# Performance work log

Measured on AMD Instinct MI355X. Metric: run time of the kernel, lower is better.

## Reference

```python
"""Hybrid streaming-encoder trunk: DEPTH layers of a macaron hybrid block.

Each layer (pre-RMSNorm, plain residual adds):
  x = x + 1/2 * SwiGLU_1(RMSNorm(x))
  h = RMSNorm(x); z = h @ w_in   (single combined projection, columns partitioned)
     head group A (16 channel blocks, width 1024): Griffin recurrent branch
        gelu(gate) * RG-LRU(causal depthwise conv4(x_branch))
     head group B (8 heads x 128, width 1024): chunked attention, chunk 64,
        each chunk attends to itself + previous 8 chunks (gathered 9-chunk band),
        learned per-head relative-position bias on clipped distance
     y = concat(RMSNorm_A(yA), RMSNorm_B(yB)) @ w_out ; x = x + y
  x = x + 1/2 * SwiGLU_2(RMSNorm(x))
Final RMSNorm.

Input x: (BATCH, SEQ, D_MODEL) float32. Output: (BATCH, SEQ, D_MODEL).
Per-layer parameters are stacked along a leading DEPTH axis.
"""
import jax, jax.numpy as jnp
from jax import lax
import numpy as np

D_MODEL = 2048
BATCH = 16
SEQ = 2048
DEPTH = 2

CHUNK = 64
LEFT_CHUNKS = 8
BAND_CHUNKS = LEFT_CHUNKS + 1
D_MIX = D_MODEL
D_LRU = D_MIX // 2
LRU_HEADS = 16
LRU_BLOCK = D_LRU // LRU_HEADS
CONV_WIDTH = 4
LRU_C = 8.0
D_ATT = D_MIX - D_LRU
ATT_HEADS = 8
HEAD_DIM = D_ATT // ATT_HEADS
MAX_REL = 128
N_REL = 2 * MAX_REL + 1
D_FF = 5632
D_IN = 2 * D_LRU + 3 * D_ATT
EPS = 1e-6
NEG_INF = -1e30


def rmsnorm(x, g):
    xf = x.astype(jnp.float32)
    y = xf * lax.rsqrt(jnp.mean(xf * xf, axis=-1, keepdims=True) + EPS)
    return (y * g.astype(jnp.float32)).astype(x.dtype)


def swiglu(h, w_gate, w_up, w_down):
    return (jax.nn.silu(h @ w_gate) * (h @ w_up)) @ w_down


def causal_dwconv(x, w, b):
    s = x.shape[1]
    xp = jnp.pad(x, ((0, 0), (CONV_WIDTH - 1, 0), (0, 0)))
    y = b
    for k in range(CONV_WIDTH):
        y = y + xp[:, k:k + s] * w[k]
    return y


def block_diag_linear(x, w, b):
    bsz, s, _ = x.shape
    xh = x.reshape(bsz, s, LRU_HEADS, LRU_BLOCK)
    return jnp.einsum('bshi,hij->bshj', xh, w).reshape(bsz, s, D_LRU) + b


def _lin_rec_combine(e1, e2):
    a1, b1 = e1
    a2, b2 = e2
    return a1 * a2, a2 * b1 + b2


def rg_lru(x, w_a, b_a, w_x, b_x, lam):
    r = jax.nn.sigmoid(block_diag_linear(x, w_a, b_a)).astype(jnp.float32)
    i = jax.nn.sigmoid(block_diag_linear(x, w_x, b_x)).astype(jnp.float32)
    log_a = -LRU_C * r * jax.nn.softplus(-lam.astype(jnp.float32))
    a = jnp.exp(log_a)
    mult = jnp.sqrt(-jnp.expm1(2.0 * log_a))
    u = mult * i * x.astype(jnp.float32)
    _, h = lax.associative_scan(_lin_rec_combine, (a, u), axis=1)
    return h.astype(x.dtype)


def chunk_attention(q, k, v, rel_table):
    bsz, s, _ = q.shape
    nc = s // CHUNK
    q = q.reshape(bsz, nc, CHUNK, ATT_HEADS, HEAD_DIM)
    k = k.reshape(bsz, nc, CHUNK, ATT_HEADS, HEAD_DIM)
    v = v.reshape(bsz, nc, CHUNK, ATT_HEADS, HEAD_DIM)
    pad = ((0, 0), (LEFT_CHUNKS, 0), (0, 0), (0, 0), (0, 0))
    kp = jnp.pad(k, pad)
    vp = jnp.pad(v, pad)
    band_idx = np.arange(nc)[:, None] + np.arange(BAND_CHUNKS)[None, :]
    nk = BAND_CHUNKS * CHUNK
    kb = kp[:, band_idx].reshape(bsz, nc, nk, ATT_HEADS, HEAD_DIM)
    vb = vp[:, band_idx].reshape(bsz, nc, nk, ATT_HEADS, HEAD_DIM)
    scores = jnp.einsum('bcqhd,bckhd->bhcqk', q, kb).astype(jnp.float32) * (HEAD_DIM ** -0.5)
    key_off = (np.arange(BAND_CHUNKS)[:, None] * CHUNK - LEFT_CHUNKS * CHUNK
               + np.arange(CHUNK)[None, :]).reshape(-1)
    rel = key_off[None, :] - np.arange(CHUNK)[:, None]
    rel_idx = np.clip(rel, -MAX_REL, MAX_REL) + MAX_REL
    bias = rel_table[:, rel_idx].astype(jnp.float32)
    valid = (np.arange(nc)[:, None] - LEFT_CHUNKS + np.arange(BAND_CHUNKS)[None, :]) >= 0
    valid = np.repeat(valid, CHUNK, axis=1)
    scores = scores + bias[None, :, None]
    scores = jnp.where(valid[None, None, :, None, :], scores, NEG_INF)
    p = jax.nn.softmax(scores, axis=-1).astype(v.dtype)
    o = jnp.einsum('bhcqk,bckhd->bcqhd', p, vb)
    return o.reshape(bsz, s, D_ATT)


def setup_inputs(seed: int = 0) -> dict:
    key = jax.random.key(seed)
    ks = jax.random.split(key, 24)
    f32 = jnp.float32

    def nrm(k, shape, fan_in):
        return jax.random.normal(k, shape, f32) * (fan_in ** -0.5)

    def gain(k, shape):
        return 1.0 + 0.02 * jax.random.normal(k, shape, f32)

    u = jax.random.uniform(ks[13], (DEPTH, D_LRU), f32, 0.9, 0.999)
    sig = u ** (1.0 / LRU_C)
    lam = jnp.log(sig) - jnp.log1p(-sig)
    return {
        "x": jax.random.normal(ks[0], (BATCH, SEQ, D_MODEL), f32),
        "ffn1_norm": gain(ks[1], (DEPTH, D_MODEL)),
        "ffn1_w_gate": nrm(ks[2], (DEPTH, D_MODEL, D_FF), D_MODEL),
        "ffn1_w_up": nrm(ks[3], (DEPTH, D_MODEL, D_FF), D_MODEL),
        "ffn1_w_down": nrm(ks[4], (DEPTH, D_FF, D_MODEL), D_FF),
        "mix_norm": gain(ks[5], (DEPTH, D_MODEL)),
        "w_in": nrm(ks[6], (DEPTH, D_MODEL, D_IN), D_MODEL),
        "conv_w": nrm(ks[7], (DEPTH, CONV_WIDTH, D_LRU), CONV_WIDTH),
        "conv_b": 0.01 * jax.random.normal(ks[8], (DEPTH, D_LRU), f32),
        "lru_gate_a_w": nrm(ks[9], (DEPTH, LRU_HEADS, LRU_BLOCK, LRU_BLOCK), LRU_BLOCK),
        "lru_gate_a_b": 0.01 * jax.random.normal(ks[10], (DEPTH, D_LRU), f32),
        "lru_gate_x_w": nrm(ks[11], (DEPTH, LRU_HEADS, LRU_BLOCK, LRU_BLOCK), LRU_BLOCK),
        "lru_gate_x_b": 0.01 * jax.random.normal(ks[12], (DEPTH, D_LRU), f32),
        "lru_lambda": lam,
        "rel_bias": 0.1 * jax.random.normal(ks[14], (DEPTH, ATT_HEADS, N_REL), f32),
        "lru_out_norm": gain(ks[15], (DEPTH, D_LRU)),
        "att_out_norm": gain(ks[16], (DEPTH, D_ATT)),
        "w_out": nrm(ks[17], (DEPTH, D_MIX, D_MODEL), D_MIX),
        "ffn2_norm": gain(ks[18], (DEPTH, D_MODEL)),
        "ffn2_w_gate": nrm(ks[19], (DEPTH, D_MODEL, D_FF), D_MODEL),
        "ffn2_w_up": nrm(ks[20], (DEPTH, D_MODEL, D_FF), D_MODEL),
        "ffn2_w_down": nrm(ks[21], (DEPTH, D_FF, D_MODEL), D_FF),
        "final_norm": gain(ks[22], (D_MODEL,)),
    }


def reference(x, ffn1_norm, ffn1_w_gate, ffn1_w_up, ffn1_w_down, mix_norm, w_in,
              conv_w, conv_b, lru_gate_a_w, lru_gate_a_b, lru_gate_x_w, lru_gate_x_b,
              lru_lambda, rel_bias, lru_out_norm, att_out_norm, w_out,
              ffn2_norm, ffn2_w_gate, ffn2_w_up, ffn2_w_down, final_norm):
    splits = [D_LRU, 2 * D_LRU, 2 * D_LRU + D_ATT, 2 * D_LRU + 2 * D_ATT]
    for l in range(DEPTH):
        h = rmsnorm(x, ffn1_norm[l])
        x = x + 0.5 * swiglu(h, ffn1_w_gate[l], ffn1_w_up[l], ffn1_w_down[l])
        h = rmsnorm(x, mix_norm[l])
        z = h @ w_in[l]
        xl, gl, q, k, v = jnp.split(z, splits, axis=-1)
        xl = causal_dwconv(xl, conv_w[l], conv_b[l])
        y_lru = rg_lru(xl, lru_gate_a_w[l], lru_gate_a_b[l], lru_gate_x_w[l],
                       lru_gate_x_b[l], lru_lambda[l]) * jax.nn.gelu(gl)
        y_att = chunk_attention(q, k, v, rel_bias[l])
        y = jnp.concatenate([rmsnorm(y_lru, lru_out_norm[l]),
                             rmsnorm(y_att, att_out_norm[l])], axis=-1)
        x = x + y @ w_out[l]
        h = rmsnorm(x, ffn2_norm[l])
        x = x + 0.5 * swiglu(h, ffn2_w_gate[l], ffn2_w_up[l], ffn2_w_down[l])
    return rmsnorm(x, final_norm)
```

## Files before the change

### kernel.hip

```cpp
#include <hip/hip_runtime.h>
#include <hip/hip_cooperative_groups.h>
#include <cstdio>
#include <cstdint>
namespace cg = cooperative_groups;

#define LAS __attribute__((address_space(3)))
#define LAUNDER(v) asm volatile("" : "+v"(v))
typedef unsigned short bf16_t;
typedef short bf16x8 __attribute__((ext_vector_type(8)));
typedef float f32x4 __attribute__((ext_vector_type(4)));
typedef float f32x2 __attribute__((ext_vector_type(2)));
typedef unsigned u32x4 __attribute__((ext_vector_type(4)));
typedef unsigned u32x2 __attribute__((ext_vector_type(2)));

constexpr int NB = 16, SEQ = 2048, M = NB * SEQ, D = 2048, FF = 5632, DIN = 5120, DL = 1024, NH = 8, HD = 128, NREL = 257, DEPTH = 2;
constexpr int ZLD = 3072;
constexpr float EPS = 1e-6f;
constexpr float LOG2E = 1.4426950408889634f;

constexpr size_t MiB = 1u << 20;
constexpr size_t SZ_WGU = (size_t)2 * FF * D * 2, SZ_WD = (size_t)D * FF * 2, SZ_WIN = (size_t)DIN * D * 2, SZ_WOUT = (size_t)D * D * 2;
constexpr size_t OFF_WGU1 = 0, OFF_WD1 = OFF_WGU1 + SZ_WGU, OFF_WIN = OFF_WD1 + SZ_WD, OFF_WOUT = OFF_WIN + SZ_WIN, OFF_WGU2 = OFF_WOUT + SZ_WOUT, OFF_WD2 = OFF_WGU2 + SZ_WGU;
constexpr size_t LAYER_W = OFF_WD2 + SZ_WD;
static_assert(LAYER_W == 160 * MiB, "weights per layer");
constexpr size_t WS_BIG = 2 * LAYER_W;
constexpr size_t WS_VT = WS_BIG + (size_t)M * ZLD * 2;
constexpr size_t WS_KH = WS_VT + (size_t)M * 1024 * 2;
constexpr size_t WS_H = WS_BIG + 352 * MiB;
constexpr size_t WS_H2 = WS_H + 128 * MiB;
constexpr size_t WS_SSQ = WS_H2 + 128 * MiB;
constexpr size_t WS_CTL = WS_SSQ + 8 * MiB;
constexpr size_t CTL_BYTES = 16384;
constexpr size_t WS_END = WS_CTL + 1 * MiB;
static_assert((size_t)M * FF * 2 == 352 * MiB, "hidden size");

constexpr int NWAVES = 8, NTHREADS = 512;
constexpr int LDS_BYTES = 147456;

__device__ __forceinline__ unsigned cvt_pk_bf16(float lo, float hi) { unsigned r; asm volatile("v_cvt_pk_bf16_f32 %0, %1, %2" : "=v"(r) : "v"(lo), "v"(hi)); return r; }
__device__ __forceinline__ float bf_lo(unsigned u) { return __uint_as_float(u << 16); }
__device__ __forceinline__ float bf_hi(unsigned u) { return __uint_as_float(u & 0xffff0000u); }
__device__ __forceinline__ float fast_exp2(float x) { return __builtin_amdgcn_exp2f(x); }
__device__ __forceinline__ float fast_rcp(float x) { return __builtin_amdgcn_rcpf(x); }
__device__ __forceinline__ float sigmoidf_(float x) { return fast_rcp(1.0f + fast_exp2(-LOG2E * x)); }

namespace pg8 {
// ... 20 lines not shown


constexpr int LDS_RS = 131072 + 1024, LDS_RSPM = 131072 + 2048 + 64, LDS_SSP = 131072 + 4096;
__device__ __forceinline__ void rs_panel(LAS unsigned char* lds, const float* ssq, int pm) {
    volatile LAS int* pmL = (volatile LAS int*)(lds + LDS_RSPM); LAS float* rsL = (LAS float*)(lds + LDS_RS);
    if (pmL[0] != pm) {
        asm volatile("s_waitcnt lgkmcnt(0)" ::: "memory"); __builtin_amdgcn_s_barrier();
        const int t = threadIdx.x;
        if (t < 256) { const f32x4* pp = (const f32x4*)(ssq + (size_t)(pm * 256 + t) * 8); const f32x4 pa = pp[0], pb = pp[1];
            rsL[t] = __builtin_amdgcn_rsqf((((pa.x + pa.y) + (pa.z + pa.w)) + ((pb.x + pb.y) + (pb.z + pb.w))) * (1.0f / D) + EPS); }
        if (t == 0) pmL[0] = pm;
        asm volatile("s_waitcnt vmcnt(0) lgkmcnt(0)" ::: "memory"); __builtin_amdgcn_s_barrier();
    }
}
struct EpiSwiGLU {
    static constexpr bool PERM = true, AFTER_DRAIN = false;
    bf16_t* O; int ldc; const float* ssq; LAS unsigned char* lds;
    __device__ __forceinline__ void operator()(const f32x4 (&acc)[2][2][4][2], const Unit& u, int wr, int wc, int fr, int fq) const {
        rs_panel(lds, ssq, u.pm);
        const LAS float* rsL = (const LAS float*)(lds + LDS_RS) + wr * 64 + fr;
        const int row0 = u.pm * BM + wr * 64 + fr; const int col0 = u.pn * HALF + wc * 32 + 8 * fq;
#pragma unroll
        for (int ai = 0; ai < 2; ++ai)
#pragma unroll
            for (int m = 0; m < 4; ++m) {
                bf16_t* rowp = O + (size_t)(row0 + ai * HALF + m * 16) * ldc + col0;
                const float rs = rsL[ai * HALF + m * 16];
                float v[8];
#pragma unroll
                for (int n = 0; n < 2; ++n)
#pragma unroll
                    for (int i = 0; i < 4; ++i) { const float g = acc[ai][0][m][n][i] * rs, up = acc[ai][1][m][n][i] * rs; v[n * 4 + i] = g * sigmoidf_(g) * up; }
                u32x4 w; w.x = cvt_pk_bf16(v[0], v[1]); w.y = cvt_pk_bf16(v[2], v[3]); w.z = cvt_pk_bf16(v[4], v[5]); w.w = cvt_pk_bf16(v[6], v[7]);
                *(u32x4*)rowp = w;
            }
    }
};
template <bool HALFSC> struct EpiResid {
    static constexpr bool PERM = false, AFTER_DRAIN = false;
    bf16_t* xb; float* ssq_part; LAS unsigned char* lds;
    __device__ __forceinline__ void operator()(const f32x4 (&acc)[2][2][4][2], const Unit& u, int wr, int wc, int fr, int fq) const {
        const float scale_ = HALFSC ? 0.5f : 1.0f; bf16_t* const xb_ = xb; float* const ssq_ = ssq_part;
        LAS float* pl = (LAS float*)(lds + LDS_SSP);
        const int col0 = u.pn * BM + wc * 32 + 4 * fq;
        const size_t base = (size_t)(u.pm * BM + wr * 64 + fr) * D + col0;
        u32x2 r[2][2][2][2];
#define ER_LOAD(buf, bb) do { _Pragma("unroll") for (int mm = 0; mm < 2; ++mm) _Pragma("unroll") for (int bj = 0; bj < 2; ++bj) _Pragma("unroll") for (int n = 0; n < 2; ++n) \
            r[buf][mm][bj][n] = *(const u32x2*)(xb_ + base + (size_t)(((bb) >> 1) * HALF + (((bb) & 1) * 2 + mm) * 16) * D + bj * HALF + n * 16); } while (0)
        ER_LOAD(0, 0);
#pragma unroll
        for (int bb = 0; bb < 4; ++bb) {
            if (bb < 3) ER_LOAD((bb + 1) & 1, bb + 1);
            const int ai = bb >> 1;
#pragma unroll
// ... 3 lines not shown
#pragma unroll
                    for (int n = 0; n < 2; ++n) { const u32x2 rr = r[bb & 1][mm][bj][n]; const f32x4 a = acc[ai][bj][m][n];
                        const float o0 = bf_lo(rr.x) + a.x * scale_, o1 = bf_hi(rr.x) + a.y * scale_, o2 = bf_lo(rr.y) + a.z * scale_, o3 = bf_hi(rr.y) + a.w * scale_;
                        u32x2 w; w.x = cvt_pk_bf16(o0, o1); w.y = cvt_pk_bf16(o2, o3); *(u32x2*)(xb_ + off + bj * HALF + n * 16) = w;
                        ssum += (o0 * o0 + o1 * o1) + (o2 * o2 + o3 * o3); }
                ssum += __shfl_xor(ssum, 16); ssum += __shfl_xor(ssum, 32);
                if (fq == 0) pl[(rowl + wr * 64 + fr) * 4 + wc] = ssum;
            }
        }
#undef ER_LOAD
        asm volatile("s_waitcnt lgkmcnt(0)" ::: "memory"); __builtin_amdgcn_s_barrier();
        const int t = threadIdx.x;
        if (t < 256) { const f32x4 p = *(const LAS f32x4*)(pl + t * 4); ssq_[(size_t)(u.pm * BM + t) * 8 + u.pn] = (p.x + p.y) + (p.z + p.w); }
    }
};
struct EpiZ {
    static constexpr bool PERM = true, AFTER_DRAIN = false;
    bf16_t* Z; bf16_t* Vt; bf16_t* Kh; const float* ssq; LAS unsigned char* lds;
    __device__ __forceinline__ void operator()(const f32x4 (&acc)[2][2][4][2], const Unit& u, int wr, int wc, int fr, int fq) const {
        rs_panel(lds, ssq, u.pm);
        float rs[2][4];
        { const LAS float* rsL = (const LAS float*)(lds + LDS_RS) + wr * 64 + fr;
#pragma unroll
          for (int ai = 0; ai < 2; ++ai)
#pragma unroll
            for (int m = 0; m < 4; ++m) rs[ai][m] = rsL[ai * HALF + m * 16]; }
        if (u.pn >= 12 && u.pn < 16) {
            const int b = (u.pm * BM) / SEQ; const int s0 = (u.pm * BM) % SEQ + wr * 64 + fr;
#pragma unroll
            for (int bj = 0; bj < 2; ++bj) {
                const int head = (u.pn - 12) * 2 + bj;
                bf16_t* hb = Kh + ((size_t)(b * NH + head) * SEQ + s0) * HD + wc * 32 + 8 * fq;
// ... 83 lines not shown
        if (wr == 1) PG8_BAR;
        PG8_WAIT_V(2); PG8_BAR;
        PG8_STAGE(PG8_SB(1, 0), cB + kstep, voffB); PG8_STAGE(PG8_SA(1, 0), cA + kstep, voffA); PG8_STAGE(PG8_SB(1, 1), cB + hstep + kstep, voffB);
        PG8_WAIT_V(6); PG8_BAR;
    } else {
        PG8_STAGE(PG8_SB(0, 0), cB, voffB); PG8_STAGE(PG8_SA(0, 0), cA, voffA); PG8_STAGE(PG8_SB(0, 1), cB + hstep, voffB); PG8_STAGE(PG8_SA(0, 1), cA + hstep, voffA);
        if (wr == 1) PG8_BAR;
        PG8_WAIT_V(4); PG8_BAR;
        PG8_STAGE(PG8_SB(1, 0), cB + kstep, voffB); PG8_STAGE(PG8_SA(1, 0), cA + kstep, voffA); PG8_STAGE(PG8_SB(1, 1), cB + hstep + kstep, voffB);
        PG8_WAIT_V(6); PG8_BAR;
    }
    for (;;) {
        const bool has_next = S.next(ui + 1, nxt);
        const char* nA = has_next ? (const char*)g.A + (size_t)nxt.pm * tstep : cA; const char* nB = has_next ? (const char*)g.Bt + (size_t)nxt.pn * tstep : cB;
        for (int t = 0; t < nt; t += 2) {
            const bool last = (t == nt - 2);
            const char* a1 = cA + (size_t)(t + 1) * kstep;
            const char* a2 = last ? nA : cA + (size_t)(t + 2) * kstep; const char* b2 = last ? nB : cB + (size_t)(t + 2) * kstep;
            const char* a3 = a2 + kstep; const char* b3 = b2 + kstep;
            if (last && has_next) S.a_ready(nxt);
            if constexpr (SP2) {
            PG8_LDB(B0, 0, 0); PG8_LDB(B1, 0, 1); PG8_SCHED; PG8_LDA(At, 0, 0); PG8_STAGE(PG8_SA(1, 1), a1 + hstep, voffA);
            PG8_WAIT_V(8); PG8_WAIT_L(0); PG8_BAR; PG8_MMA(0, 0, At, B0); PG8_MMA(0, 1, At, B1); PG8_BAR; PG8_SCHED;
            PG8_LDA(At, 0, 1); PG8_STAGE(PG8_SB(0, 0), b2, voffB); PG8_STAGE(PG8_SB(0, 1), b2 + hstep, voffB); PG8_STAGE(PG8_SA(0, 0), a2, voffA);
            PG8_WAIT_V(8); PG8_WAIT_L(0); PG8_BAR; PG8_MMA(1, 0, At, B0); PG8_MMA(1, 1, At, B1); PG8_BAR; PG8_SCHED;
            PG8_LDB(B0, 1, 0); PG8_LDB(B1, 1, 1); PG8_SCHED; PG8_LDA(At, 1, 0); PG8_STAGE(PG8_SA(0, 1), a2 + hstep, voffA);
            PG8_WAIT_V(8); PG8_WAIT_L(0); PG8_BAR; PG8_MMA(0, 0, At, B0); PG8_MMA(0, 1, At, B1); PG8_BAR; PG8_SCHED;
            PG8_LDA(At, 1, 1); PG8_STAGE(PG8_SB(1, 0), b3, voffB); PG8_STAGE(PG8_SB(1, 1), b3 + hstep, voffB); PG8_STAGE(PG8_SA(1, 0), a3, voffA);
            PG8_WAIT_V(8); PG8_WAIT_L(0); PG8_BAR; PG8_MMA(1, 0, At, B0); PG8_MMA(1, 1, At, B1); PG8_BAR; PG8_SCHED;
            } else {
// ... 5 lines not shown
            PG8_BAR; PG8_WAIT_L(0); PG8_MMA(1, 0, At, B0); PG8_BAR; PG8_SCHED;
            PG8_STAGE(PG8_SB(0, 1), b2 + hstep, voffB);
            PG8_WAIT_V(6); PG8_BAR; PG8_MMA(1, 1, At, B1); PG8_BAR;
            PG8_LDB(B0, 1, 0); PG8_SCHED; PG8_LDA(At, 1, 0); PG8_STAGE(PG8_SA(0, 1), a2 + hstep, voffA);
            PG8_WAIT_L(8); PG8_BAR; PG8_WAIT_L(0); PG8_MMA(0, 0, At, B0); PG8_BAR; PG8_SCHED;
            PG8_LDB(B1, 1, 1); PG8_STAGE(PG8_SB(1, 0), b3, voffB);
            PG8_BAR; PG8_WAIT_L(0); PG8_MMA(0, 1, At, B1); PG8_BAR;
            PG8_LDA(At, 1, 1); PG8_STAGE(PG8_SA(1, 0), a3, voffA);
            PG8_BAR; PG8_WAIT_L(0); PG8_MMA(1, 0, At, B0); PG8_BAR; PG8_SCHED;
            PG8_STAGE(PG8_SB(1, 1), b3 + hstep, voffB);
            PG8_WAIT_V(6); PG8_BAR; PG8_MMA(1, 1, At, B1); PG8_BAR;
            }
        }
        if constexpr (ALIGN_EPI) { if (wr == 0) PG8_BAR; }
        if constexpr (!Epi::AFTER_DRAIN) { E(acc, cur, wr, wc, fr, fq); S.done(cur); }
        if (!has_next) break;
#pragma unroll
        for (int a = 0; a < 2; ++a)
#pragma unroll
            for (int b = 0; b < 2; ++b)
#pragma unroll
                for (int m = 0; m < 4; ++m)
#pragma unroll
                    for (int n = 0; n < 2; ++n) acc[a][b][m][n] = (f32x4){0.f, 0.f, 0.f, 0.f};
        cur = nxt; cA = nA; cB = nB; ++ui;
        if constexpr (ALIGN_EPI) { if (wr == 1) PG8_BAR; }
    }
    PG8_WAIT_V(0);
    if constexpr (!ALIGN_EPI) { if (wr == 0) PG8_BAR; }
    PG8_BAR;
// ... 6 lines not shown
#undef PG8_WAIT_V
#undef PG8_WAIT_L
#undef PG8_BAR
#undef PG8_SCHED
}
}

#define LDS_WAIT() asm volatile("s_waitcnt lgkmcnt(0)" ::: "memory")

__device__ __forceinline__ float wave_sum(float v) {
#pragma unroll
    for (int o = 1; o < 64; o <<= 1) v += __shfl_xor(v, o);
    return v;
}

__device__ __forceinline__ void p0_transpose_item(const float* W, const float* gain, int K, int N, bf16_t* WT, int ilv, LAS float* scr, int item, int lane) {
    const int nblk = N / 32, kb = item / nblk, nb = item % nblk, k0 = 64 * kb, n0 = 32 * nb;
#pragma unroll 8
    for (int i = 0; i < 32; ++i) { const int kk = 2 * i + (lane >> 5); scr[kk * 33 + (lane & 31)] = W[(size_t)(k0 + kk) * N + n0 + (lane & 31)]; }
    LDS_WAIT(); asm volatile("" ::: "memory");
    const int c = lane & 7;
    f32x4 g0 = (f32x4){1.f, 1.f, 1.f, 1.f}, g1 = g0;
    if (gain) { g0 = *(const f32x4*)(gain + k0 + 8 * c); g1 = *(const f32x4*)(gain + k0 + 8 * c + 4); }
#pragma unroll
    for (int j = 0; j < 4; ++j) { const int n = (lane >> 3) + 8 * j; const LAS float* s = scr + (8 * c) * 33 + n;
        u32x4 o; o.x = cvt_pk_bf16(s[0 * 33] * g0.x, s[1 * 33] * g0.y); o.y = cvt_pk_bf16(s[2 * 33] * g0.z, s[3 * 33] * g0.w); o.z = cvt_pk_bf16(s[4 * 33] * g1.x, s[5 * 33] * g1.y); o.w = cvt_pk_bf16(s[6 * 33] * g1.z, s[7 * 33] * g1.w);
        const int nn = n0 + n; const int row = ilv < 0 ? nn : ((nn >> 7) * 256 + (nn & 127) + ilv);
        *(u32x4*)(WT + (size_t)row * K + k0 + 8 * c) = o; }
    LDS_WAIT(); asm volatile("" ::: "memory");
}

__device__ __forceinline__ void rms_rows_bf16(const float* x, const float* g, bf16_t* out, int gw, int NGW, int lane) {
    LAUNDER(lane);
    f32x4 gv[8];
#pragma unroll
    for (int j = 0; j < 8; ++j) gv[j] = *(const f32x4*)(g + 4 * lane + 256 * j);
    for (int m = gw; m < M; m += NGW) {
        const f32x4* xr = (const f32x4*)(x + (size_t)m * D) + lane; f32x4 v[8]; float s = 0.f;
// ... 79 lines not shown
        }
        const float r0 = 1.0f / sqrtf(wave_sum(s0) * (1.0f / 1024.f) + EPS), r1 = 1.0f / sqrtf(wave_sum(s1) * (1.0f / 1024.f) + EPS);
#pragma unroll
        for (int j = 0; j < 4; ++j) { const float r = j < 2 ? r0 : r1; u32x4 w;
            w.x = cvt_pk_bf16(v[j][0] * r * gv[j][0].x, v[j][1] * r * gv[j][0].y); w.y = cvt_pk_bf16(v[j][2] * r * gv[j][0].z, v[j][3] * r * gv[j][0].w);
            w.z = cvt_pk_bf16(v[j][4] * r * gv[j][1].x, v[j][5] * r * gv[j][1].y); w.w = cvt_pk_bf16(v[j][6] * r * gv[j][1].z, v[j][7] * r * gv[j][1].w);
            yr[64 * j] = w; }
    }
}

constexpr int LM_BIAS = 0;
constexpr int LM_CW = 8448;
constexpr int LM_CB = 9472;
constexpr int LM_P = 10240;
constexpr int LM_H = 18432;
__device__ __forceinline__ void lru_unit(LAS unsigned char* lds, const bf16_t* zm, bf16_t* yraw, const float* conv_w, const float* conv_b, const float* wa, const float* ba,
                                         const float* wx, const float* bx, const float* lam, int b, int hb, int tid) {
    LAUNDER(tid);
    const int lane = tid & 63, w = tid >> 6, fr = lane & 15, fq = lane >> 4;
    LAS float* cwL = (LAS float*)(lds + LM_CW); LAS float* cbL = (LAS float*)(lds + LM_CB); LAS float* PL = (LAS float*)(lds + LM_P); LAS float* HL = (LAS float*)(lds + LM_H);
    if (tid < 256) cwL[tid] = conv_w[(tid >> 6) * DL + hb * 64 + (tid & 63)];
    else if (tid < 320) cbL[tid - 256] = conv_b[hb * 64 + tid - 256];
    bf16x8 WA[4][2], WX[4][2];
#pragma unroll
    for (int nt = 0; nt < 4; ++nt)
#pragma unroll
        for (int ks = 0; ks < 2; ++ks) {
            const float* pa = wa + ((size_t)hb * 64 + ks * 32 + 8 * fq) * 64 + nt * 16 + fr; const float* px = wx + ((size_t)hb * 64 + ks * 32 + 8 * fq) * 64 + nt * 16 + fr;
            u32x4 ua, ux;
            ua.x = cvt_pk_bf16(pa[0 * 64], pa[1 * 64]); ua.y = cvt_pk_bf16(pa[2 * 64], pa[3 * 64]); ua.z = cvt_pk_bf16(pa[4 * 64], pa[5 * 64]); ua.w = cvt_pk_bf16(pa[6 * 64], pa[7 * 64]);
            ux.x = cvt_pk_bf16(px[0 * 64], px[1 * 64]); ux.y = cvt_pk_bf16(px[2 * 64], px[3 * 64]); ux.z = cvt_pk_bf16(px[4 * 64], px[5 * 64]); ux.w = cvt_pk_bf16(px[6 * 64], px[7 * 64]);
// ... 48 lines not shown
                const f32x4 c0 = *(const LAS f32x4*)(cbL + ch0), c1 = *(const LAS f32x4*)(cbL + ch0 + 4);
                float a8[8] = {c0.x, c0.y, c0.z, c0.w, c1.x, c1.y, c1.z, c1.w};
#pragma unroll
                for (int tap = 0; tap < 4; ++tap) {
                    const bool ok = (tA - 3 + tap) >= 0;
                    u32x4 xr = XR[ks][tap];
                    if (!ok) xr = (u32x4){0u, 0u, 0u, 0u};
                    const f32x4 w0 = *(const LAS f32x4*)(cwL + tap * 64 + ch0), w1 = *(const LAS f32x4*)(cwL + tap * 64 + ch0 + 4);
                    a8[0] += w0.x * bf_lo(xr.x); a8[1] += w0.y * bf_hi(xr.x); a8[2] += w0.z * bf_lo(xr.y); a8[3] += w0.w * bf_hi(xr.y);
                    a8[4] += w1.x * bf_lo(xr.z); a8[5] += w1.y * bf_hi(xr.z); a8[6] += w1.z * bf_lo(xr.w); a8[7] += w1.w * bf_hi(xr.w);
                }
                u32x4 pk; pk.x = cvt_pk_bf16(a8[0], a8[1]); pk.y = cvt_pk_bf16(a8[2], a8[3]); pk.z = cvt_pk_bf16(a8[4], a8[5]); pk.w = cvt_pk_bf16(a8[6], a8[7]);
                XC[ks] = __builtin_bit_cast(bf16x8, pk);
                GL[ks] = __builtin_bit_cast(bf16x8, GR[ks]);
            }
#pragma unroll
            for (int nt = 0; nt < 4; ++nt) {
                f32x4 ga = (f32x4){0.f, 0.f, 0.f, 0.f}, gx = ga, xo = ga, go = ga;
#pragma unroll
                for (int ks = 0; ks < 2; ++ks) { ga = __builtin_amdgcn_mfma_f32_16x16x32_bf16(XC[ks], WA[nt][ks], ga, 0, 0, 0); gx = __builtin_amdgcn_mfma_f32_16x16x32_bf16(XC[ks], WX[nt][ks], gx, 0, 0, 0); }
                xo = __builtin_amdgcn_mfma_f32_16x16x32_bf16(XC[nt >> 1], ID[nt & 1], xo, 0, 0, 0);
                if (pass) go = __builtin_amdgcn_mfma_f32_16x16x32_bf16(GL[nt >> 1], ID[nt & 1], go, 0, 0, 0);
#pragma unroll
                for (int j = 0; j < 4; ++j) {
                    const float r = sigmoidf_(ga[j] + pba[nt]), ig = sigmoidf_(gx[j] + pbx[nt]);
                    const float la = pcl[nt] * r;
                    const float a = fast_exp2(la * LOG2E);
                    const float x2 = 2.0f * la;
                    float ome = -x2 * (1.0f + x2 * 0.5f * (1.0f + x2 * (1.0f / 3.0f)));
                    if (x2 < -0.03f) ome = 1.0f - a * a;
                    const float u = sqrtf(ome) * ig * xo[j];
                    hst[nt] = a * hst[nt] + u;
                    if (pass == 0) pst[nt] *= a;
                    else {
                        const float gv = go[j];
                        const float gel = gv * sigmoidf_(1.5957691216057308f * (gv + 0.044715f * gv * gv * gv));
                        const unsigned o = cvt_pk_bf16(hst[nt] * gel, 0.f);
                        yraw[(size_t)(b * SEQ + tbaseD + i * 4 + j) * D + hb * 64 + nt * 16 + fr] = (bf16_t)(o & 0xffffu);
                    }
                }
            }
#pragma unroll
            for (int ks = 0; ks < 2; ++ks) {
#pragma unroll
                for (int tap = 0; tap < 4; ++tap) XR[ks][tap] = XN[ks][tap];
                GR[ks] = GN[ks];
            }
        }
        if (pass == 0) {
            const int seg = 4 * w + fq;
#pragma unroll
            for (int nt = 0; nt < 4; ++nt) { PL[seg * 64 + nt * 16 + fr] = pst[nt]; HL[seg * 64 + nt * 16 + fr] = hst[nt]; }
            __syncthreads();
#pragma unroll
            for (int nt = 0; nt < 4; ++nt) hst[nt] = 0.f;
// ... 20 lines not shown
            const int qpos = c * 64 + qh * 32 + qt * 16 + fr; \
            float sv[8]; float bm = -1e30f; \
            _Pragma("unroll") for (int t = 0; t < 2; ++t) _Pragma("unroll") for (int j = 0; j < 4; ++j) { float bv_; \
                if (FAR) bv_ = bias0; else { int rel = k0 + 8 * fq + 4 * t + j - qpos; rel = rel < -128 ? -128 : (rel > 128 ? 128 : rel); bv_ = bias[rel + 128]; } \
                const float s_ = St[t][qt][j] * SC + bv_; sv[t * 4 + j] = s_; bm = fmaxf(bm, s_); } \
            bm = fmaxf(bm, __shfl_xor(bm, 16)); bm = fmaxf(bm, __shfl_xor(bm, 32)); \
            const float mn = fmaxf(mrun[qt], bm); const float alpha = fast_exp2(mrun[qt] - mn); mrun[qt] = mn; \
            float ps = 0.f; \
            _Pragma("unroll") for (int e = 0; e < 8; ++e) { sv[e] = fast_exp2(sv[e] - mn); ps += sv[e]; } \
            lrun[qt] = lrun[qt] * alpha + ps; \
            _Pragma("unroll") for (int dt = 0; dt < 8; ++dt) O[dt][qt] = O[dt][qt] * alpha; \
            u32x4 pk; pk.x = cvt_pk_bf16(sv[0], sv[1]); pk.y = cvt_pk_bf16(sv[2], sv[3]); pk.z = cvt_pk_bf16(sv[4], sv[5]); pk.w = cvt_pk_bf16(sv[6], sv[7]); \
            Pf[qt] = __builtin_bit_cast(bf16x8, pk); } \
        _Pragma("unroll") for (int dt = 0; dt < 8; ++dt) _Pragma("unroll") for (int qt = 0; qt < 2; ++qt) O[dt][qt] = __builtin_amdgcn_mfma_f32_16x16x32_bf16(Vf[dt], Pf[qt], O[dt][qt], 0, 0, 0); \
    } while (0)
__device__ __forceinline__ void attn_block(LAS unsigned char* lds, const bf16_t* zm, const bf16_t* Kh, const bf16_t* Vt, bf16_t* yraw, const LAS float* biasAll, int b, int h, int g, int tid) {
    LAUNDER(tid);
    const int lane = tid & 63, wave = tid >> 6, fr = lane & 15, fq = lane >> 4;
    const int c = 4 * g + (wave >> 1), qh = wave & 1;
    const LAS float* bias = biasAll + h * NREL;
    const float bias0 = bias[0];
    const float SC = 0.08838834764831845f * LOG2E;
    bf16x8 Q[2][4];
#pragma unroll
    for (int qt = 0; qt < 2; ++qt) { const size_t tok = (size_t)b * SEQ + c * 64 + qh * 32 + qt * 16 + fr;
#pragma unroll
        for (int ks = 0; ks < 4; ++ks) Q[qt][ks] = *(const bf16x8*)(zm + tok * ZLD + 2048 + h * HD + ks * 32 + 8 * fq); }
    f32x4 O[8][2];
#pragma unroll
    for (int dt = 0; dt < 8; ++dt)
#pragma unroll
// ... 19 lines not shown
        const int k0n = (lo + (sn >> 1)) * 64 + (sn & 1) * 32;
        const u32x4 kv = *(const u32x4*)(kg + (size_t)k0n * HD); const u32x4 vv = *(const u32x4*)(vg + k0n);
        const LAS unsigned char* sb = st + (s & 1) * 16384;
        if (kc >= c - 8 && kc <= c) {
            if (kc <= c - 3) ATT_COMPUTE(true); else ATT_COMPUTE(false);
        }
        LAS unsigned char* nb = st + ((s + 1) & 1) * 16384;
        *(LAS u32x4*)(nb + kst) = kv; *(LAS u32x4*)(nb + vst) = vv;
        __syncthreads();
    }
#pragma unroll
    for (int qt = 0; qt < 2; ++qt) {
        float l = lrun[qt]; l += __shfl_xor(l, 16); l += __shfl_xor(l, 32);
        const float inv = 1.0f / l;
        bf16_t* op = yraw + ((size_t)b * SEQ + c * 64 + qh * 32 + qt * 16 + fr) * D + 1024 + h * HD + 4 * fq;
#pragma unroll
        for (int dt = 0; dt < 8; ++dt) { const f32x4 o = O[dt][qt] * inv; u32x2 w; w.x = cvt_pk_bf16(o.x, o.y); w.y = cvt_pk_bf16(o.z, o.w); *(u32x2*)(op + dt * 16) = w; }
    }
}
#undef ATT_COMPUTE

#define XB_TMO      128
#define XB_XCNT(j)  (256  + 64 * (j))
#define XB_XSUB(j)  (1280 + 64 * (j))
#define XB_XGEN(j)  (2304 + 64 * (j))
#define XB_TOP      3328
#define XB_TOPGEN   3392
#define XCD_BAR_WORDS 3456
#define XB_SPIN_CAP (1u << 18)
__device__ __forceinline__ unsigned xb_ld(unsigned* p)              { return __hip_atomic_load(p, __ATOMIC_RELAXED, __HIP_MEMORY_SCOPE_AGENT); }
__device__ __forceinline__ unsigned xb_add(unsigned* p, unsigned v) { return __hip_atomic_fetch_add(p, v, __ATOMIC_RELAXED, __HIP_MEMORY_SCOPE_AGENT); }
__device__ __forceinline__ unsigned xb_xcc_id() { return (unsigned)__builtin_amdgcn_s_getreg((3 << 11) | 20) & 0xFu; }
// ... 55 lines not shown
    cg::grid_group grid = cg::this_grid();
    const int tid = threadIdx.x, lane = tid & 63, wave = __builtin_amdgcn_readfirstlane(tid >> 6);
    const int G = gridDim.x, bx = blockIdx.x;
    const int gw = bx * NWAVES + wave, NGW = G * NWAVES;
    typedef const float* cfp;
    const __attribute__((address_space(4))) cfp* inp = (const __attribute__((address_space(4))) cfp*)__builtin_amdgcn_kernarg_segment_ptr();
#define INP(k) (inp[k])
#define LAUNDER_S(v) asm volatile("" : "+s"(v))
    unsigned char* ws = args.ws;
    float* out = args.out;
    volatile LAS unsigned* bst = (volatile LAS unsigned*)(lds + 131072 + 64);
    if (tid < 2) bst[tid] = 0u;
    __syncthreads();
    (void)xcd_barrier_post((unsigned*)(ws + WS_CTL), bst);
#define GRID_BAR() do { XcdBarrier xb_; xb_.bar = (unsigned*)(args.ws + WS_CTL); xb_.x = xb_xcc_id(); xb_.st = (volatile LAS unsigned*)(lds + 131072 + 64); xcd_barrier(xb_); } while (0)
    bf16_t* HID = (bf16_t*)(ws + WS_BIG); bf16_t* ZM = (bf16_t*)(ws + WS_BIG); bf16_t* VT = (bf16_t*)(ws + WS_VT); bf16_t* KH = (bf16_t*)(ws + WS_KH); bf16_t* HB = (bf16_t*)(ws + WS_H); bf16_t* HB2 = (bf16_t*)(ws + WS_H2); float* SSQ = (float*)(ws + WS_SSQ);

    {
        LAS float* scr = (LAS float*)(lds + wave * 16384);
        constexpr int I_G = (D / 64) * (FF / 32), I_D = (FF / 64) * (D / 32), I_IN = (D / 64) * (DIN / 32), I_O = (D / 64) * (D / 32);
        constexpr int PER_LAYER = 4 * I_G + 2 * I_D + I_IN + I_O;
        for (int it = gw; it < DEPTH * PER_LAYER; it += NGW) {
            const int l = it / PER_LAYER; int r = it % PER_LAYER;
            unsigned char* wl = ws + (size_t)l * LAYER_W;
            if (r < I_G) { p0_transpose_item(INP(2) + (size_t)l * D * FF, INP(1) + (size_t)l * D, D, FF, (bf16_t*)(wl + OFF_WGU1), 0, scr, r, lane); continue; } r -= I_G;
            if (r < I_G) { p0_transpose_item(INP(3) + (size_t)l * D * FF, INP(1) + (size_t)l * D, D, FF, (bf16_t*)(wl + OFF_WGU1), 128, scr, r, lane); continue; } r -= I_G;
            if (r < I_D) { p0_transpose_item(INP(4) + (size_t)l * FF * D, nullptr, FF, D, (bf16_t*)(wl + OFF_WD1), -1, scr, r, lane); continue; } r -= I_D;
            if (r < I_IN) { p0_transpose_item(INP(6) + (size_t)l * D * DIN, INP(5) + (size_t)l * D, D, DIN, (bf16_t*)(wl + OFF_WIN), -1, scr, r, lane); continue; } r -= I_IN;
            if (r < I_O) { p0_transpose_item(INP(17) + (size_t)l * D * D, nullptr, D, D, (bf16_t*)(wl + OFF_WOUT), -1, scr, r, lane); continue; } r -= I_O;
            if (r < I_G) { p0_transpose_item(INP(19) + (size_t)l * D * FF, INP(18) + (size_t)l * D, D, FF, (bf16_t*)(wl + OFF_WGU2), 0, scr, r, lane); continue; } r -= I_G;
            if (r < I_G) { p0_transpose_item(INP(20) + (size_t)l * D * FF, INP(18) + (size_t)l * D, D, FF, (bf16_t*)(wl + OFF_WGU2), 128, scr, r, lane); continue; } r -= I_G;
            p0_transpose_item(INP(21) + (size_t)l * FF * D, nullptr, FF, D, (bf16_t*)(wl + OFF_WD2), -1, scr, r, lane);
        }
        cast_rows_bf16(INP(0), HB, SSQ, gw, NGW, lane);
    }
    grid.sync();

#pragma unroll 1
    for (int l = 0; l < DEPTH; ++l) {
        unsigned char* wl = ws + (size_t)l * LAYER_W;
#pragma unroll 1
        for (int f = 0; f < 2; ++f) {
            LAUNDER_S(inp);
            {
// ... 12 lines not shown
            if (f == 0) {
                {
                    pg8::Gemm g{HB, (const bf16_t*)(wl + OFF_WIN), M, DIN, D}; pg8::StaticOrder S; S.init(M, DIN, G, bx);
                    { if (tid == 0) *(volatile LAS int*)(lds + pg8::LDS_RSPM) = -1; __syncthreads(); }
                    pg8::EpiZ E{ZM, VT, KH, SSQ + (size_t)(3 * l + 1) * M * 8, lds};
                    pg8::gemm_phase<pg8::EpiZ, pg8::StaticOrder, true, true>(lds, g, S, E);
                }
                GRID_BAR();
                {
                    LAS float* biasL = (LAS float*)(lds + LM_BIAS);
                    const float* rb = INP(14) + (size_t)l * NH * NREL;
                    int tid_m = tid; LAUNDER(tid_m);
                    for (int i = tid_m; i < NH * NREL; i += NTHREADS) biasL[i] = rb[i] * LOG2E;
                    __syncthreads();
                    for (int u = bx; u < NB * 16; u += G)
                        lru_unit(lds, ZM, HB2, INP(7) + (size_t)l * 4 * DL, INP(8) + (size_t)l * DL, INP(9) + (size_t)l * 16 * 64 * 64, INP(10) + (size_t)l * DL,
                                 INP(11) + (size_t)l * 16 * 64 * 64, INP(12) + (size_t)l * DL, INP(13) + (size_t)l * DL, u >> 4, u & 15, tid);
                    for (int bu = bx; bu < 1024; bu += G) {
                        const int kk = bu >> 8, bxv = bu & 255;
                        const int ag = ((bxv & 7) + 2 * kk) & 7, ap = (bxv >> 3) + 32 * kk;
                        attn_block(lds, ZM, KH, VT, HB2, biasL, ap >> 3, ap & 7, ag, tid);
                    }
                }
                GRID_BAR();
                ynorm_rows(HB2, INP(15) + (size_t)l * DL, INP(16) + (size_t)l * DL, gw, NGW, lane);
                GRID_BAR();
                {
                    pg8::Gemm g{HB2, (const bf16_t*)(wl + OFF_WOUT), M, D, D}; pg8::StaticOrder S; S.init(M, D, G, bx);
                    pg8::EpiResid<false> E{HB, SSQ + (size_t)(3 * l + 2) * M * 8, lds};
                    pg8::gemm_phase<pg8::EpiResid<false>, pg8::StaticOrder, true, true>(lds, g, S, E);
                }
                GRID_BAR();
            } else {
                if (l + 1 == DEPTH) rms_rows_bf16_to_f32(HB, INP(22), out, gw, NGW, lane);
            }
        }
    }
}

extern "C" void kernel_launch(void* const* d_in, const int* in_sizes, int n_in, void* d_out, int out_size, void* d_ws, size_t ws_size, hipStream_t stream) {
    static int grid = 0;
    if (grid == 0) {
        if (n_in != 23 || in_sizes[0] != M * D || out_size != M * D || ws_size < WS_END) {
            fprintf(stderr, "kernel_launch: unexpected shapes: n_in %d in0 %d out %d ws %zu (need %zu)\n", n_in, n_in > 0 ? in_sizes[0] : -1, out_size, ws_size, (size_t)WS_END); grid = -1; return; }
        int dev = 0, cus = 0, per_cu = 0;
// ... 17 lines not shown
```

Before: 10.23 ms.

## Fuse output RMSNorms into w_out GEMM via partial sums and folded gains

```diff
diff --git a/kernel.hip b/kernel.hip
--- a/kernel.hip
+++ b/kernel.hip
@@ -29,7 +29,8 @@
 constexpr size_t WS_H = WS_BIG + 352 * MiB;
 constexpr size_t WS_H2 = WS_H + 128 * MiB;
 constexpr size_t WS_SSQ = WS_H2 + 128 * MiB;
-constexpr size_t WS_CTL = WS_SSQ + 8 * MiB;
+constexpr size_t WS_YP = WS_SSQ + 8 * MiB;
+constexpr size_t WS_CTL = WS_YP + 4 * MiB;
 constexpr size_t CTL_BYTES = 16384;
 constexpr size_t WS_END = WS_CTL + 1 * MiB;
 static_assert((size_t)M * FF * 2 == 352 * MiB, "hidden size");
@@ -80,7 +81,7 @@
     }
 }
 struct EpiSwiGLU {
-    static constexpr bool PERM = true, AFTER_DRAIN = false;
+    static constexpr bool PERM = true, AFTER_DRAIN = false, MIDK = false;
     bf16_t* O; int ldc; const float* ssq; LAS unsigned char* lds;
     __device__ __forceinline__ void operator()(const f32x4 (&acc)[2][2][4][2], const Unit& u, int wr, int wc, int fr, int fq) const {
         rs_panel(lds, ssq, u.pm);
@@ -103,7 +104,7 @@
     }
 };
 template <bool HALFSC> struct EpiResid {
-    static constexpr bool PERM = false, AFTER_DRAIN = false;
+    static constexpr bool PERM = false, AFTER_DRAIN = false, MIDK = false;
     bf16_t* xb; float* ssq_part; LAS unsigned char* lds;
     __device__ __forceinline__ void operator()(const f32x4 (&acc)[2][2][4][2], const Unit& u, int wr, int wc, int fr, int fq) const {
         const float scale_ = HALFSC ? 0.5f : 1.0f; bf16_t* const xb_ = xb; float* const ssq_ = ssq_part;
@@ -137,8 +138,73 @@
         if (t < 256) { const f32x4 p = *(const LAS f32x4*)(pl + t * 4); ssq_[(size_t)(u.pm * BM + t) * 8 + u.pn] = (p.x + p.y) + (p.z + p.w); }
     }
 };
+constexpr int LDS_RS2 = 131072 + 8192, LDS_RS2PM = 131072 + 8192 + 2048 + 64;
+__device__ __forceinline__ void rs2_panel(LAS unsigned char* lds, const float* yp, int pm) {
+    volatile LAS int* pmL = (volatile LAS int*)(lds + LDS_RS2PM); LAS f32x2* rsL = (LAS f32x2*)(lds + LDS_RS2);
+    if (pmL[0] != pm) {
+        asm volatile("s_waitcnt lgkmcnt(0)" ::: "memory"); __builtin_amdgcn_s_barrier();
+        const int t = threadIdx.x;
+        if (t < 256) { const f32x4* pp = (const f32x4*)(yp + (size_t)(pm * 256 + t) * 24);
+            const f32x4 a0 = pp[0], a1 = pp[1], a2 = pp[2], a3 = pp[3], b0 = pp[4], b1 = pp[5];
+            const float sl = (((a0.x + a0.y) + (a0.z + a0.w)) + ((a1.x + a1.y) + (a1.z + a1.w))) + (((a2.x + a2.y) + (a2.z + a2.w)) + ((a3.x + a3.y) + (a3.z + a3.w)));
+            const float sa = ((b0.x + b0.y) + (b0.z + b0.w)) + ((b1.x + b1.y) + (b1.z + b1.w));
+            const float va = sa * (1.0f / 1024.f) + EPS, vl = sl * (1.0f / 1024.f) + EPS;
+            rsL[t] = (f32x2){__builtin_amdgcn_rsqf(va), __builtin_amdgcn_rsqf(vl) * sqrtf(va)}; }
+        if (t == 0) pmL[0] = pm;
+        asm volatile("s_waitcnt vmcnt(0) lgkmcnt(0)" ::: "memory"); __builtin_amdgcn_s_barrier();
+    }
+}
+struct EpiResidY {
+    static constexpr bool PERM = false, AFTER_DRAIN = false, MIDK = true;
+    bf16_t* xb; float* ssq_part; const float* yp; LAS unsigned char* lds;
+    __device__ __forceinline__ void prep(const Unit& u) const { rs2_panel(lds, yp, u.pm); }
+    __device__ __forceinline__ void mid(f32x4 (&acc)[2][2][4][2], const Unit& u, int wr, int wc, int fr, int fq) const {
+        const LAS f32x2* rsL = (const LAS f32x2*)(lds + LDS_RS2) + wr * 64 + fr;
+#pragma unroll
+        for (int ai = 0; ai < 2; ++ai)
+#pragma unroll
+            for (int m = 0; m < 4; ++m) { const float q = rsL[ai * HALF + m * 16].y;
+#pragma unroll
+                for (int bj = 0; bj < 2; ++bj)
+#pragma unroll
+                    for (int n = 0; n < 2; ++n) acc[ai][bj][m][n] = acc[ai][bj][m][n] * q; }
+    }
+    __device__ __forceinline__ void operator()(const f32x4 (&acc)[2][2][4][2], const Unit& u, int wr, int wc, int fr, int fq) const {
+        bf16_t* const xb_ = xb; float* const ssq_ = ssq_part;
+        LAS float* pl = (LAS float*)(lds + LDS_SSP);
+        const LAS f32x2* rsL = (const LAS f32x2*)(lds + LDS_RS2) + wr * 64 + fr;
+        const int col0 = u.pn * BM + wc * 32 + 4 * fq;
+        const size_t base = (size_t)(u.pm * BM + wr * 64 + fr) * D + col0;
+        u32x2 r[2][2][2][2];
+#define ER_LOAD(buf, bb) do { _Pragma("unroll") for (int mm = 0; mm < 2; ++mm) _Pragma("unroll") for (int bj = 0; bj < 2; ++bj) _Pragma("unroll") for (int n = 0; n < 2; ++n) \
+            r[buf][mm][bj][n] = *(const u32x2*)(xb_ + base + (size_t)(((bb) >> 1) * HALF + (((bb) & 1) * 2 + mm) * 16) * D + bj * HALF + n * 16); } while (0)
+        ER_LOAD(0, 0);
+#pragma unroll
+        for (int bb = 0; bb < 4; ++bb) {
+            if (bb < 3) ER_LOAD((bb + 1) & 1, bb + 1);
+            const int ai = bb >> 1;
+#pragma unroll
+            for (int mm = 0; mm < 2; ++mm) { const int m = (bb & 1) * 2 + mm; const int rowl = ai * HALF + m * 16; const size_t off = base + (size_t)rowl * D; float ssum = 0.f;
+                const float scale_ = rsL[rowl].x;
+#pragma unroll
+                for (int bj = 0; bj < 2; ++bj)
+#pragma unroll
+                    for (int n = 0; n < 2; ++n) { const u32x2 rr = r[bb & 1][mm][bj][n]; const f32x4 a = acc[ai][bj][m][n];
+                        const float o0 = bf_lo(rr.x) + a.x * scale_, o1 = bf_hi(rr.x) + a.y * scale_, o2 = bf_lo(rr.y) + a.z * scale_, o3 = bf_hi(rr.y) + a.w * scale_;
+                        u32x2 w; w.x = cvt_pk_bf16(o0, o1); w.y = cvt_pk_bf16(o2, o3); *(u32x2*)(xb_ + off + bj * HALF + n * 16) = w;
+                        ssum += (o0 * o0 + o1 * o1) + (o2 * o2 + o3 * o3); }
+                ssum += __shfl_xor(ssum, 16); ssum += __shfl_xor(ssum, 32);
+                if (fq == 0) pl[(rowl + wr * 64 + fr) * 4 + wc] = ssum;
+            }
+        }
+#undef ER_LOAD
+        asm volatile("s_waitcnt lgkmcnt(0)" ::: "memory"); __builtin_amdgcn_s_barrier();
+        const int t = threadIdx.x;
+        if (t < 256) { const f32x4 p = *(const LAS f32x4*)(pl + t * 4); ssq_[(size_t)(u.pm * BM + t) * 8 + u.pn] = (p.x + p.y) + (p.z + p.w); }
+    }
+};
 struct EpiZ {
-    static constexpr bool PERM = true, AFTER_DRAIN = false;
+    static constexpr bool PERM = true, AFTER_DRAIN = false, MIDK = false;
     bf16_t* Z; bf16_t* Vt; bf16_t* Kh; const float* ssq; LAS unsigned char* lds;
     __device__ __forceinline__ void operator()(const f32x4 (&acc)[2][2][4][2], const Unit& u, int wr, int wc, int fr, int fq) const {
         rs_panel(lds, ssq, u.pm);
@@ -252,6 +318,7 @@
         const bool has_next = S.next(ui + 1, nxt);
         const char* nA = has_next ? (const char*)g.A + (size_t)nxt.pm * tstep : cA; const char* nB = has_next ? (const char*)g.Bt + (size_t)nxt.pn * tstep : cB;
         for (int t = 0; t < nt; t += 2) {
+            if constexpr (Epi::MIDK) { if (t == (nt >> 1)) E.mid(acc, cur, wr, wc, fr, fq); }
             const bool last = (t == nt - 2);
             const char* a1 = cA + (size_t)(t + 1) * kstep;
             const char* a2 = last ? nA : cA + (size_t)(t + 2) * kstep; const char* b2 = last ? nB : cB + (size_t)(t + 2) * kstep;
@@ -287,6 +354,7 @@
         }
         if constexpr (ALIGN_EPI) { if (wr == 0) PG8_BAR; }
         if constexpr (!Epi::AFTER_DRAIN) { E(acc, cur, wr, wc, fr, fq); S.done(cur); }
+        if constexpr (Epi::MIDK) { if (has_next) E.prep(nxt); }
         if (!has_next) break;
 #pragma unroll
         for (int a = 0; a < 2; ++a)
@@ -323,14 +391,14 @@
     return v;
 }
 
-__device__ __forceinline__ void p0_transpose_item(const float* W, const float* gain, int K, int N, bf16_t* WT, int ilv, LAS float* scr, int item, int lane) {
+__device__ __forceinline__ void p0_transpose_item(const float* W, const float* gain, int K, int N, bf16_t* WT, int ilv, LAS float* scr, int item, int lane, const float* gain2 = nullptr) {
     const int nblk = N / 32, kb = item / nblk, nb = item % nblk, k0 = 64 * kb, n0 = 32 * nb;
 #pragma unroll 8
     for (int i = 0; i < 32; ++i) { const int kk = 2 * i + (lane >> 5); scr[kk * 33 + (lane & 31)] = W[(size_t)(k0 + kk) * N + n0 + (lane & 31)]; }
     LDS_WAIT(); asm volatile("" ::: "memory");
     const int c = lane & 7;
     f32x4 g0 = (f32x4){1.f, 1.f, 1.f, 1.f}, g1 = g0;
-    if (gain) { g0 = *(const f32x4*)(gain + k0 + 8 * c); g1 = *(const f32x4*)(gain + k0 + 8 * c + 4); }
+    if (gain) { const float* gp = (gain2 && k0 >= 1024) ? gain2 + (k0 - 1024) : gain + k0; g0 = *(const f32x4*)(gp + 8 * c); g1 = *(const f32x4*)(gp + 8 * c + 4); }
 #pragma unroll
     for (int j = 0; j < 4; ++j) { const int n = (lane >> 3) + 8 * j; const LAS float* s = scr + (8 * c) * 33 + n;
         u32x4 o; o.x = cvt_pk_bf16(s[0 * 33] * g0.x, s[1 * 33] * g0.y); o.y = cvt_pk_bf16(s[2 * 33] * g0.z, s[3 * 33] * g0.w); o.z = cvt_pk_bf16(s[4 * 33] * g1.x, s[5 * 33] * g1.y); o.w = cvt_pk_bf16(s[6 * 33] * g1.z, s[7 * 33] * g1.w);
@@ -440,7 +508,7 @@
 constexpr int LM_CB = 9472;
 constexpr int LM_P = 10240;
 constexpr int LM_H = 18432;
-__device__ __forceinline__ void lru_unit(LAS unsigned char* lds, const bf16_t* zm, bf16_t* yraw, const float* conv_w, const float* conv_b, const float* wa, const float* ba,
+__device__ __forceinline__ void lru_unit(LAS unsigned char* lds, const bf16_t* zm, bf16_t* yraw, float* yp, const float* conv_w, const float* conv_b, const float* wa, const float* ba,
                                          const float* wx, const float* bx, const float* lam, int b, int hb, int tid) {
     LAUNDER(tid);
     const int lane = tid & 63, w = tid >> 6, fr = lane & 15, fq = lane >> 4;
@@ -519,6 +587,7 @@
                 XC[ks] = __builtin_bit_cast(bf16x8, pk);
                 GL[ks] = __builtin_bit_cast(bf16x8, GR[ks]);
             }
+            float psq[4] = {0.f, 0.f, 0.f, 0.f};
 #pragma unroll
             for (int nt = 0; nt < 4; ++nt) {
                 f32x4 ga = (f32x4){0.f, 0.f, 0.f, 0.f}, gx = ga, xo = ga, go = ga;
@@ -540,10 +609,16 @@
                     else {
                         const float gv = go[j];
                         const float gel = gv * sigmoidf_(1.5957691216057308f * (gv + 0.044715f * gv * gv * gv));
-                        const unsigned o = cvt_pk_bf16(hst[nt] * gel, 0.f);
+                        const float ov = hst[nt] * gel; psq[j] += ov * ov;
+                        const unsigned o = cvt_pk_bf16(ov, 0.f);
                         yraw[(size_t)(b * SEQ + tbaseD + i * 4 + j) * D + hb * 64 + nt * 16 + fr] = (bf16_t)(o & 0xffffu);
                     }
                 }
+            }
+            if (pass) {
+#pragma unroll
+                for (int j = 0; j < 4; ++j) { float q = psq[j]; q += __shfl_xor(q, 1); q += __shfl_xor(q, 2); q += __shfl_xor(q, 4); q += __shfl_xor(q, 8);
+                    if (fr == 0) yp[(size_t)(b * SEQ + tbaseD + i * 4 + j) * 24 + hb] = q; }
             }
 #pragma unroll
             for (int ks = 0; ks < 2; ++ks) {
@@ -594,7 +669,7 @@
             Pf[qt] = __builtin_bit_cast(bf16x8, pk); } \
         _Pragma("unroll") for (int dt = 0; dt < 8; ++dt) _Pragma("unroll") for (int qt = 0; qt < 2; ++qt) O[dt][qt] = __builtin_amdgcn_mfma_f32_16x16x32_bf16(Vf[dt], Pf[qt], O[dt][qt], 0, 0, 0); \
     } while (0)
-__device__ __forceinline__ void attn_block(LAS unsigned char* lds, const bf16_t* zm, const bf16_t* Kh, const bf16_t* Vt, bf16_t* yraw, const LAS float* biasAll, int b, int h, int g, int tid) {
+__device__ __forceinline__ void attn_block(LAS unsigned char* lds, const bf16_t* zm, const bf16_t* Kh, const bf16_t* Vt, bf16_t* yraw, float* yp, const LAS float* biasAll, int b, int h, int g, int tid) {
     LAUNDER(tid);
     const int lane = tid & 63, wave = tid >> 6, fr = lane & 15, fq = lane >> 4;
     const int c = 4 * g + (wave >> 1), qh = wave & 1;
@@ -644,8 +719,11 @@
         float l = lrun[qt]; l += __shfl_xor(l, 16); l += __shfl_xor(l, 32);
         const float inv = 1.0f / l;
         bf16_t* op = yraw + ((size_t)b * SEQ + c * 64 + qh * 32 + qt * 16 + fr) * D + 1024 + h * HD + 4 * fq;
-#pragma unroll
-        for (int dt = 0; dt < 8; ++dt) { const f32x4 o = O[dt][qt] * inv; u32x2 w; w.x = cvt_pk_bf16(o.x, o.y); w.y = cvt_pk_bf16(o.z, o.w); *(u32x2*)(op + dt * 16) = w; }
+        float q = 0.f;
+#pragma unroll
+        for (int dt = 0; dt < 8; ++dt) { const f32x4 o = O[dt][qt] * inv; u32x2 w; w.x = cvt_pk_bf16(o.x, o.y); w.y = cvt_pk_bf16(o.z, o.w); *(u32x2*)(op + dt * 16) = w; q += (o.x * o.x + o.y * o.y) + (o.z * o.z + o.w * o.w); }
+        q += __shfl_xor(q, 16); q += __shfl_xor(q, 32);
+        if (fq == 0) yp[((size_t)b * SEQ + c * 64 + qh * 32 + qt * 16 + fr) * 24 + 16 + h] = q;
     }
 }
 #undef ATT_COMPUTE
@@ -731,7 +809,7 @@
     __syncthreads();
     (void)xcd_barrier_post((unsigned*)(ws + WS_CTL), bst);
 #define GRID_BAR() do { XcdBarrier xb_; xb_.bar = (unsigned*)(args.ws + WS_CTL); xb_.x = xb_xcc_id(); xb_.st = (volatile LAS unsigned*)(lds + 131072 + 64); xcd_barrier(xb_); } while (0)
-    bf16_t* HID = (bf16_t*)(ws + WS_BIG); bf16_t* ZM = (bf16_t*)(ws + WS_BIG); bf16_t* VT = (bf16_t*)(ws + WS_VT); bf16_t* KH = (bf16_t*)(ws + WS_KH); bf16_t* HB = (bf16_t*)(ws + WS_H); bf16_t* HB2 = (bf16_t*)(ws + WS_H2); float* SSQ = (float*)(ws + WS_SSQ);
+    bf16_t* HID = (bf16_t*)(ws + WS_BIG); bf16_t* ZM = (bf16_t*)(ws + WS_BIG); bf16_t* VT = (bf16_t*)(ws + WS_VT); bf16_t* KH = (bf16_t*)(ws + WS_KH); bf16_t* HB = (bf16_t*)(ws + WS_H); bf16_t* HB2 = (bf16_t*)(ws + WS_H2); float* SSQ = (float*)(ws + WS_SSQ); float* YP = (float*)(ws + WS_YP);
 
     {
         LAS float* scr = (LAS float*)(lds + wave * 16384);
@@ -744,7 +822,7 @@
             if (r < I_G) { p0_transpose_item(INP(3) + (size_t)l * D * FF, INP(1) + (size_t)l * D, D, FF, (bf16_t*)(wl + OFF_WGU1), 128, scr, r, lane); continue; } r -= I_G;
             if (r < I_D) { p0_transpose_item(INP(4) + (size_t)l * FF * D, nullptr, FF, D, (bf16_t*)(wl + OFF_WD1), -1, scr, r, lane); continue; } r -= I_D;
             if (r < I_IN) { p0_transpose_item(INP(6) + (size_t)l * D * DIN, INP(5) + (size_t)l * D, D, DIN, (bf16_t*)(wl + OFF_WIN), -1, scr, r, lane); continue; } r -= I_IN;
-            if (r < I_O) { p0_transpose_item(INP(17) + (size_t)l * D * D, nullptr, D, D, (bf16_t*)(wl + OFF_WOUT), -1, scr, r, lane); continue; } r -= I_O;
+            if (r < I_O) { p0_transpose_item(INP(17) + (size_t)l * D * D, INP(15) + (size_t)l * DL, D, D, (bf16_t*)(wl + OFF_WOUT), -1, scr, r, lane, INP(16) + (size_t)l * DL); continue; } r -= I_O;
             if (r < I_G) { p0_transpose_item(INP(19) + (size_t)l * D * FF, INP(18) + (size_t)l * D, D, FF, (bf16_t*)(wl + OFF_WGU2), 0, scr, r, lane); continue; } r -= I_G;
             if (r < I_G) { p0_transpose_item(INP(20) + (size_t)l * D * FF, INP(18) + (size_t)l * D, D, FF, (bf16_t*)(wl + OFF_WGU2), 128, scr, r, lane); continue; } r -= I_G;
             p0_transpose_item(INP(21) + (size_t)l * FF * D, nullptr, FF, D, (bf16_t*)(wl + OFF_WD2), -1, scr, r, lane);
@@ -787,21 +865,21 @@
                     for (int i = tid_m; i < NH * NREL; i += NTHREADS) biasL[i] = rb[i] * LOG2E;
                     __syncthreads();
                     for (int u = bx; u < NB * 16; u += G)
-                        lru_unit(lds, ZM, HB2, INP(7) + (size_t)l * 4 * DL, INP(8) + (size_t)l * DL, INP(9) + (size_t)l * 16 * 64 * 64, INP(10) + (size_t)l * DL,
+                        lru_unit(lds, ZM, HB2, YP, INP(7) + (size_t)l * 4 * DL, INP(8) + (size_t)l * DL, INP(9) + (size_t)l * 16 * 64 * 64, INP(10) + (size_t)l * DL,
                                  INP(11) + (size_t)l * 16 * 64 * 64, INP(12) + (size_t)l * DL, INP(13) + (size_t)l * DL, u >> 4, u & 15, tid);
                     for (int bu = bx; bu < 1024; bu += G) {
                         const int kk = bu >> 8, bxv = bu & 255;
                         const int ag = ((bxv & 7) + 2 * kk) & 7, ap = (bxv >> 3) + 32 * kk;
-                        attn_block(lds, ZM, KH, VT, HB2, biasL, ap >> 3, ap & 7, ag, tid);
+                        attn_block(lds, ZM, KH, VT, HB2, YP, biasL, ap >> 3, ap & 7, ag, tid);
                     }
                 }
                 GRID_BAR();
-                ynorm_rows(HB2, INP(15) + (size_t)l * DL, INP(16) + (size_t)l * DL, gw, NGW, lane);
-                GRID_BAR();
                 {
                     pg8::Gemm g{HB2, (const bf16_t*)(wl + OFF_WOUT), M, D, D}; pg8::StaticOrder S; S.init(M, D, G, bx);
-                    pg8::EpiResid<false> E{HB, SSQ + (size_t)(3 * l + 2) * M * 8, lds};
-                    pg8::gemm_phase<pg8::EpiResid<false>, pg8::StaticOrder, true, true>(lds, g, S, E);
+                    { if (tid == 0) *(volatile LAS int*)(lds + pg8::LDS_RS2PM) = -1; __syncthreads(); }
+                    pg8::EpiResidY E{HB, SSQ + (size_t)(3 * l + 2) * M * 8, YP, lds};
+                    { pg8::Unit u0; if (S.next(0, u0)) E.prep(u0); }
+                    pg8::gemm_phase<pg8::EpiResidY, pg8::StaticOrder, true, true>(lds, g, S, E);
                 }
                 GRID_BAR();
             } else {
```

Result: no change. 10.21 ms (-0.1%).
